# Optimization experiments

Measured on AMD Instinct MI355X. Metric: run time of the kernel, lower is better.

The kernel has to match this reference:

```python
"""Two layers of a bidirectional hybrid encoder trunk with parallel head groups.

Each layer: RMSNorm -> one combined input projection whose columns are split
among three token-mixer head groups that all read the same normalised input:
  A) bidirectional gated linear attention (GLA, chunked, low-rank per-key decay)
  B) bidirectional HGRN2 gated linear recurrence with state expansion and a
     learned per-layer forget-gate lower bound that grows with depth
  C) multi-head latent attention (low-rank q / kv latents, decoupled rotary key)
The three group outputs are concatenated over head groups and mapped by one
output projection, then a residual add; then RMSNorm -> SwiGLU FFN -> residual.
A final RMSNorm closes the trunk.

Inputs:  x (BATCH, SEQ, D_MODEL) float32, positions (BATCH, SEQ) int32, weights.
Output:  (BATCH, SEQ, D_MODEL).
"""
import jax, jax.numpy as jnp
from jax import lax
import numpy as np

D_MODEL = 2048
BATCH = 2
SEQ = 16384
DEPTH = 2

GLA_HEADS = 4
GLA_DK = 64
GLA_DV = 128
GLA_GATE_RANK = 16
GLA_GATE_TEMP = 16.0
HGRN_HEADS = 4
HGRN_DK = 128
HGRN_DV = 128
MLA_HEADS = 8
MLA_Q_RANK = 512
MLA_KV_RANK = 512
MLA_NOPE = 128
MLA_ROPE = 64
MLA_DV = 128
ROPE_THETA = 10000.0
GLA_WIDTH = GLA_HEADS * GLA_DV
HGRN_WIDTH = HGRN_HEADS * HGRN_DV
MLA_WIDTH = MLA_HEADS * MLA_DV
MIX_WIDTH = GLA_WIDTH + HGRN_WIDTH + MLA_WIDTH
IN_SPLITS = (
    GLA_HEADS * GLA_DK,
    GLA_HEADS * GLA_DK,
    GLA_WIDTH,
    GLA_GATE_RANK,
    GLA_GATE_RANK,
    GLA_WIDTH,
    HGRN_HEADS * HGRN_DK,
    HGRN_HEADS * HGRN_DK,
    HGRN_HEADS * HGRN_DK,
    HGRN_WIDTH,
    HGRN_WIDTH,
    MLA_Q_RANK,
    MLA_KV_RANK,
    MLA_ROPE,
)
D_IN = sum(IN_SPLITS)
D_FF = ((8 * D_MODEL // 3 + 255) // 256) * 256
CHUNK = 64
Q_BLOCK = 128
EPS = 1e-6


def rmsnorm(x, g):
    xf = x.astype(jnp.float32)
    y = xf * lax.rsqrt(jnp.mean(xf * xf, axis=-1, keepdims=True) + EPS) * g.astype(jnp.float32)
    return y.astype(x.dtype)


def to_heads(a, n_heads):
    b, t, _ = a.shape
    return a.reshape(b, t, n_heads, -1).transpose(0, 2, 1, 3).astype(jnp.float32)


def chunk_gated_scan(q, k, v, log_g):
    """S_t = diag(exp(log_g_t)) S_{t-1} + k_t^T v_t ; o_t = q_t S_t, chunkwise.
    q, k, log_g: (B, H, T, dk); v: (B, H, T, dv); float32."""
    b, h, t, dk = q.shape
    dv = v.shape[-1]
    n = t // CHUNK

    def to_chunks(a):
        return a.reshape(b, h, n, CHUNK, a.shape[-1]).transpose(2, 0, 1, 3, 4)

    qc, kc, vc = to_chunks(q), to_chunks(k), to_chunks(v)
    gc = jnp.cumsum(to_chunks(log_g), axis=3)
    mask = jnp.tril(jnp.ones((CHUNK, CHUNK), dtype=bool))

    def step(state, inp):
        q_, k_, v_, g_ = inp
        diff = g_[:, :, :, None, :] - g_[:, :, None, :, :]
        decay = jnp.exp(jnp.where(mask[:, :, None], diff, -jnp.inf))
        att = jnp.einsum('bhid,bhjd,bhijd->bhij', q_, k_, decay)
        o = (jnp.einsum('bhij,bhjv->bhiv', att, v_)
             + jnp.einsum('bhid,bhdv->bhiv', q_ * jnp.exp(g_), state))
        g_last = g_[:, :, -1:, :]
        k_dec = k_ * jnp.exp(g_last - g_)
        state = (state * jnp.exp(g_last[:, :, 0, :])[..., None]
                 + jnp.einsum('bhjd,bhjv->bhdv', k_dec, v_))
        return state, o

    s0 = jnp.zeros((b, h, dk, dv), jnp.float32)
    _, o = lax.scan(step, s0, (qc, kc, vc, gc))
    return o.transpose(1, 2, 0, 3, 4).reshape(b, h, t, dv)


def bidir_gated(q, k_f, k_b, v, lg_f, lg_b):
    def flip(a):
        return jnp.flip(a, axis=2)
    o_f = chunk_gated_scan(q, k_f, v, lg_f)
    o_b = flip(chunk_gated_scan(flip(q), flip(k_b), flip(v), flip(lg_b)))
    return o_f + o_b


def gated_out_norm(o, u_g, gain, n_heads):
    b, h, t, dv = o.shape
    o = o.transpose(0, 2, 1, 3)
    g = u_g.astype(jnp.float32).reshape(b, t, h, dv)
    return (rmsnorm(o, gain) * jax.nn.silu(g)).reshape(b, t, h * dv)


def gla_mixer(u_q, u_k, u_v, u_af, u_ab, u_g, gate_up, gate_bias, out_norm):
    q = to_heads(u_q, GLA_HEADS) * (GLA_DK ** -0.5)
    k = to_heads(u_k, GLA_HEADS)
    v = to_heads(u_v, GLA_HEADS)

    def log_decay(u_a, d):
        z = u_a.astype(jnp.float32) @ gate_up[d].astype(jnp.float32) + gate_bias[d].astype(jnp.float32)
        return to_heads(jax.nn.log_sigmoid(z) / GLA_GATE_TEMP, GLA_HEADS)

    o = bidir_gated(q, k, k, v, log_decay(u_af, 0), log_decay(u_ab, 1))
    return gated_out_norm(o, u_g, out_norm, GLA_HEADS).astype(u_q.dtype)


def hgrn2_mixer(u_q, u_ff, u_fb, u_i, u_g, lower_bound, out_norm):
    q = to_heads(jax.nn.silu(u_q.astype(jnp.float32)), HGRN_HEADS)
    v = to_heads(u_i, HGRN_HEADS)

    def gates(u_f, lb):
        z = to_heads(u_f, HGRN_HEADS)
        lb = lb.reshape(1, HGRN_HEADS, 1, HGRN_DK)
        key = (1.0 - lb) * jax.nn.sigmoid(-z)
        log_f = jnp.logaddexp(jnp.log(lb), jnp.log1p(-lb) + jax.nn.log_sigmoid(z))
        return key, log_f

    k_f, lf_f = gates(u_ff, lower_bound[0])
    k_b, lf_b = gates(u_fb, lower_bound[1])
    o = bidir_gated(q, k_f, k_b, v, lf_f, lf_b)
    return gated_out_norm(o, u_g, out_norm, HGRN_HEADS).astype(u_q.dtype)


def rope(x, cos, sin):
    x1, x2 = jnp.split(x, 2, axis=-1)
    return jnp.concatenate([x1 * cos - x2 * sin, x2 * cos + x1 * sin], axis=-1)


def mla_mixer(u_cq, u_ckv, u_kr, cos, sin, qa_norm, w_qb, kva_norm, w_kvb):
    b, t, _ = u_cq.shape
    dqk = MLA_NOPE + MLA_ROPE
    q = (rmsnorm(u_cq, qa_norm) @ w_qb).reshape(b, t, MLA_HEADS, dqk)
    q_rope = rope(q[..., MLA_NOPE:], cos[:, :, None, :], sin[:, :, None, :])
    q = jnp.concatenate([q[..., :MLA_NOPE], q_rope], axis=-1)
    kv = (rmsnorm(u_ckv, kva_norm) @ w_kvb).reshape(b, t, MLA_HEADS, MLA_NOPE + MLA_DV)
    k_rope = rope(u_kr, cos, sin)
    k = jnp.concatenate(
        [kv[..., :MLA_NOPE], jnp.broadcast_to(k_rope[:, :, None, :], (b, t, MLA_HEADS, MLA_ROPE))], axis=-1)
    kh = k.transpose(0, 2, 1, 3)
    vh = kv[..., MLA_NOPE:].transpose(0, 2, 1, 3)
    scale = dqk ** -0.5
    nb = t // Q_BLOCK
    qb = q.reshape(b, nb, Q_BLOCK, MLA_HEADS, dqk).transpose(1, 0, 3, 2, 4)

    def attend(qi):
        s = jnp.einsum('bhqd,bhkd->bhqk', qi, kh).astype(jnp.float32) * scale
        p = jax.nn.softmax(s, axis=-1).astype(vh.dtype)
        return jnp.einsum('bhqk,bhkd->bhqd', p, vh)

    o = lax.map(attend, qb)
    return o.transpose(1, 0, 3, 2, 4).reshape(b, t, MLA_WIDTH)


def swiglu(h, w1, w3, w2):
    return (jax.nn.silu(h @ w1) * (h @ w3)) @ w2


def setup_inputs(seed: int = 0) -> dict:
    key = jax.random.key(seed)
    ks = jax.random.split(key, 20)
    f32 = jnp.float32

    def nrm(k, shape, fan_in):
        return jax.random.normal(k, shape, f32) * (fan_in ** -0.5)

    def gain(k, shape):
        return 1.0 + 0.02 * jax.random.normal(k, shape, f32)

    x = jax.random.normal(ks[0], (BATCH, SEQ, D_MODEL), f32)
    offsets = jax.random.randint(ks[1], (BATCH, 1), 0, 4096)
    positions = (jnp.arange(SEQ, dtype=jnp.int32)[None, :] + offsets).astype(jnp.int32)
    return {
        "x": x,
        "positions": positions,
        "w_in": nrm(ks[2], (DEPTH, D_MODEL, D_IN), D_MODEL),
        "gla_gate_up": nrm(ks[3], (DEPTH, 2, GLA_GATE_RANK, GLA_HEADS * GLA_DK), GLA_GATE_RANK),
        "gla_gate_bias": 0.1 * jax.random.normal(ks[4], (DEPTH, 2, GLA_HEADS * GLA_DK), f32),
        "gla_out_norm": gain(ks[5], (DEPTH, GLA_DV)),
        "hgrn_lb_logits": 0.5 * jax.random.normal(ks[6], (2, DEPTH, HGRN_HEADS * HGRN_DK), f32),
        "hgrn_out_norm": gain(ks[7], (DEPTH, HGRN_DV)),
        "mla_qa_norm": gain(ks[8], (DEPTH, MLA_Q_RANK)),
        "mla_w_qb": nrm(ks[9], (DEPTH, MLA_Q_RANK, MLA_HEADS * (MLA_NOPE + MLA_ROPE)), MLA_Q_RANK),
        "mla_kva_norm": gain(ks[10], (DEPTH, MLA_KV_RANK)),
        "mla_w_kvb": nrm(ks[11], (DEPTH, MLA_KV_RANK, MLA_HEADS * (MLA_NOPE + MLA_DV)), MLA_KV_RANK),
        "w_out": nrm(ks[12], (DEPTH, MIX_WIDTH, D_MODEL), MIX_WIDTH),
        "norm_mix": gain(ks[13], (DEPTH, D_MODEL)),
        "norm_ffn": gain(ks[14], (DEPTH, D_MODEL)),
        "ffn_w1": nrm(ks[15], (DEPTH, D_MODEL, D_FF), D_MODEL),
        "ffn_w3": nrm(ks[16], (DEPTH, D_MODEL, D_FF), D_MODEL),
        "ffn_w2": nrm(ks[17], (DEPTH, D_FF, D_MODEL), D_FF),
        "norm_final": gain(ks[18], (D_MODEL,)),
    }


def reference(x, positions, w_in, gla_gate_up, gla_gate_bias, gla_out_norm, hgrn_lb_logits,
              hgrn_out_norm, mla_qa_norm, mla_w_qb, mla_kva_norm, mla_w_kvb, w_out,
              norm_mix, norm_ffn, ffn_w1, ffn_w3, ffn_w2, norm_final):
    inv_freq = 1.0 / (ROPE_THETA ** (jnp.arange(0, MLA_ROPE, 2, dtype=jnp.float32) / MLA_ROPE))
    ang = positions.astype(jnp.float32)[..., None] * inv_freq
    cos = jnp.cos(ang).astype(x.dtype)
    sin = jnp.sin(ang).astype(x.dtype)
    lb_cum = jnp.cumsum(jax.nn.softmax(hgrn_lb_logits.astype(jnp.float32), axis=1), axis=1)
    lower_bounds = lb_cum - lb_cum[:, :1]
    split_idx = np.cumsum(IN_SPLITS)[:-1].tolist()

    h = x
    for l in range(DEPTH):
        u = rmsnorm(h, norm_mix[l]) @ w_in[l]
        (gq, gk, gv, gaf, gab, gg, hq, hff, hfb, hi, hg, cq, ckv, kr) = jnp.split(u, split_idx, axis=-1)
        y_gla = gla_mixer(gq, gk, gv, gaf, gab, gg, gla_gate_up[l], gla_gate_bias[l], gla_out_norm[l])
        y_hgrn = hgrn2_mixer(hq, hff, hfb, hi, hg, lower_bounds[:, l], hgrn_out_norm[l])
        y_mla = mla_mixer(cq, ckv, kr, cos, sin, mla_qa_norm[l], mla_w_qb[l], mla_kva_norm[l], mla_w_kvb[l])
        mixed = jnp.concatenate([y_gla, y_hgrn, y_mla.astype(h.dtype)], axis=-1)
        h = h + mixed @ w_out[l]
        h = h + swiglu(rmsnorm(h, norm_ffn[l]), ffn_w1[l], ffn_w3[l], ffn_w2[l])
    return rmsnorm(h, norm_final)
```

## Files before the change

### kernel.hip

```cpp
#include <hip/hip_runtime.h>
#include <hip/hip_cooperative_groups.h>
#include <cstdint>
#include <cstdio>
namespace cg = cooperative_groups;
#ifndef PROBE_GEMM_REP
#define PROBE_GEMM_REP 1
#endif
#ifndef PROBE_SCAN_REP
#define PROBE_SCAN_REP 1
#endif
#ifndef PROBE_CVT_REP
#define PROBE_CVT_REP 1
#endif
#ifndef PROBE_ATT_REP
#define PROBE_ATT_REP 1
#endif
#ifndef PH_ATT
#define PH_ATT 1
#endif
#ifndef PH_S1
#define PH_S1 1
#endif
#ifndef PH_S2
#define PH_S2 1
#endif
#ifndef PH_S3
#define PH_S3 1
#endif
#ifndef PH_GEMM
#define PH_GEMM 63
#endif
#ifndef PH_MISC
#define PH_MISC 1
#endif

#define LAS __attribute__((address_space(3)))
typedef unsigned short bf16_t;
typedef short bf16x8 __attribute__((ext_vector_type(8)));
typedef short s16x4 __attribute__((ext_vector_type(4)));
typedef float f32x2 __attribute__((ext_vector_type(2)));
typedef float f32x4 __attribute__((ext_vector_type(4)));
typedef float f32x16 __attribute__((ext_vector_type(16)));
typedef unsigned u32x2 __attribute__((ext_vector_type(2)));
typedef unsigned u32x4 __attribute__((ext_vector_type(4)));

constexpr int NB = 2, T = 16384, M = NB * T, DM = 2048, DIN = 5216, DINP = 5376, DFF = 5632, DEPTH = 2;
constexpr int C_GQ = 0, C_GK = 256, C_GV = 512, C_GAF = 1024, C_GAB = 1040, C_GG = 1056, C_HQ = 1568, C_HFF = 2080, C_HFB = 2592, C_HI = 3104, C_HG = 3616,
              C_CQ = 4128, C_CKV = 4640, C_KR = 5152;
constexpr float EPS = 1e-6f;
constexpr int NCH = T / 64;
constexpr size_t MiB = 1048576;
constexpr size_t WS_WIN = 0, WS_WQB = 21 * MiB, WS_WKVB = WS_WQB + 3 * MiB / 2, WS_WOUT = WS_WKVB + 2 * MiB, WS_W13 = WS_WOUT + 8 * MiB, WS_W2 = WS_W13 + 44 * MiB;
constexpr size_t WS_XN = 99 * MiB, WS_U = 227 * MiB, WS_Q = 563 * MiB, WS_KN = 659 * MiB, WS_V = 723 * MiB, WS_KR = 787 * MiB, WS_SG = 791 * MiB, WS_SH = 855 * MiB,
                 WS_DG = 983 * MiB, WS_DH = 984 * MiB, WS_COS = 986 * MiB, WS_SIN = 990 * MiB, WS_LB = 994 * MiB, WS_BAR = 995 * MiB, WS_END = 996 * MiB, WS_HID = WS_U;
static_assert(WS_W2 + 22 * MiB <= WS_XN, "weights");
constexpr int LDS_BYTES = 131072;

struct KArgs { const void* in[19]; float* out; unsigned char* ws; };

__device__ __forceinline__ float bf2f(unsigned v) { return __uint_as_float(v << 16); }
__device__ __forceinline__ unsigned f2bf(float f) { unsigned u = __float_as_uint(f); return (u + 0x7fffu + ((u >> 16) & 1u)) >> 16; }
__device__ __forceinline__ unsigned pk2(float lo, float hi) { return f2bf(lo) | (f2bf(hi) << 16); }
typedef __bf16 bf16x2_t __attribute__((ext_vector_type(2)));
__device__ __forceinline__ unsigned cvt_pk_bf16(float lo, float hi) { f32x2 v = {lo, hi}; bf16x2_t b = __builtin_convertvector(v, bf16x2_t); return __builtin_bit_cast(unsigned, b); }
__device__ __forceinline__ float wave_sum(float v) {
#pragma unroll
    for (int o = 1; o < 64; o <<= 1) v += __shfl_xor(v, o);
    return v;
}
__device__ __forceinline__ unsigned char* opq(unsigned char* q) { asm volatile("" : "+s"(q)); return q; }
__device__ __forceinline__ int opaque_tid() { int t = threadIdx.x; asm volatile("" : "+v"(t)); return t; }
#define DBGF(ws_, cond_, bit_) do { if (cond_) atomicOr((unsigned*)((ws_) + WS_BAR) + 32, (unsigned)(bit_)); } while (0)
__device__ __forceinline__ bool badf(float v) { return !(fabsf(v) < 1e30f); }
__device__ __forceinline__ float sigmoid_(float z) { return 1.f / (1.f + __expf(-z)); }
__device__ __forceinline__ float silu_(float z) { return z * sigmoid_(z); }
__device__ __forceinline__ float logsigmoid_(float z) { return fminf(z, 0.f) - log1pf(__expf(-fabsf(z))); }
__device__ __forceinline__ void unpack8(bf16x8 v, float* f) {
#pragma unroll
    for (int e = 0; e < 8; ++e) f[e] = bf2f((unsigned)(unsigned short)v[e]);
}
__device__ __forceinline__ bf16x8 pack8(const float* f) {
    u32x4 w = {cvt_pk_bf16(f[0], f[1]), cvt_pk_bf16(f[2], f[3]), cvt_pk_bf16(f[4], f[5]), cvt_pk_bf16(f[6], f[7])};
    return __builtin_bit_cast(bf16x8, w);
}

namespace pg8 {
#define PG8_LAS __attribute__((address_space(3)))
// ... 105 lines not shown
            }
        }
        if constexpr (ALIGN_EPI) { if (wr == 0) PG8_BAR; }
        if constexpr (!Epi::AFTER_DRAIN) { E(acc, cur, wr, wc, fr, fq); S.done(cur); }
        if (!has_next) break;
#pragma unroll
        for (int a = 0; a < 2; ++a)
#pragma unroll
            for (int b = 0; b < 2; ++b)
#pragma unroll
                for (int m = 0; m < 4; ++m)
#pragma unroll
                    for (int n = 0; n < 2; ++n) acc[a][b][m][n] = (f32x4){0.f, 0.f, 0.f, 0.f};
        cur = nxt; cA = nA; cB = nB; ++ui;
        if constexpr (ALIGN_EPI) { if (wr == 1) PG8_BAR; }
    }
    PG8_WAIT_V(0);
    if constexpr (!ALIGN_EPI) { if (wr == 0) PG8_BAR; }
    PG8_BAR;
    if constexpr (Epi::AFTER_DRAIN) { E.fused(acc, cur, wr, wc, fr, fq, lds, wid, lane); S.done(cur); }
#undef PG8_SA
#undef PG8_SB
#undef PG8_STAGE
#undef PG8_LDA
#undef PG8_LDB
#undef PG8_MMA
#undef PG8_WAIT_V
#undef PG8_WAIT_L
#undef PG8_BAR
#undef PG8_SCHED
}
struct EpiU {
    static constexpr bool PERM = true, AFTER_DRAIN = false;
    bf16_t* O; int ldc;
    __device__ __forceinline__ void operator()(const f32x4 (&acc)[2][2][4][2], const Unit& u, int wr, int wc, int fr, int fq) const {
        const int row0 = u.pm * BM + wr * 64 + fr, col0 = u.pn * BM + wc * 32 + 8 * fq;
#pragma unroll
        for (int ai = 0; ai < 2; ++ai)
#pragma unroll
            for (int m = 0; m < 4; ++m) { bf16_t* rowp = O + (size_t)(row0 + ai * HALF + m * 16) * ldc + col0;
#pragma unroll
                for (int bj = 0; bj < 2; ++bj) { const f32x4 v0 = acc[ai][bj][m][0], v1 = acc[ai][bj][m][1];
                    u32x4 w; w.x = cvt_pk_bf16(v0[0], v0[1]); w.y = cvt_pk_bf16(v0[2], v0[3]); w.z = cvt_pk_bf16(v1[0], v1[1]); w.w = cvt_pk_bf16(v1[2], v1[3]);
                    *(u32x4*)(rowp + bj * HALF) = w; } }
    }
};
struct EpiQ {
    static constexpr bool PERM = true, AFTER_DRAIN = false;
    bf16_t* Q; const float* cs; const float* sn;
    __device__ __forceinline__ void operator()(const f32x4 (&acc)[2][2][4][2], const Unit& u, int wr, int wc, int fr, int fq) const {
        const int row0 = u.pm * BM + wr * 64 + fr;
#pragma unroll
        for (int ai = 0; ai < 2; ++ai)
#pragma unroll
            for (int m = 0; m < 4; ++m) { const int row = row0 + ai * HALF + m * 16, b = row / T, t = row % T;
#pragma unroll
                for (int bj = 0; bj < 2; ++bj) { const int c = u.pn * BM + bj * HALF + wc * 32 + 8 * fq, hh = c / 192, e = c % 192;
                    const f32x4 v0 = acc[ai][bj][m][0], v1 = acc[ai][bj][m][1];
                    float vals[8] = {v0[0], v0[1], v0[2], v0[3], v1[0], v1[1], v1[2], v1[3]};
                    if (e >= 128) { const int i0 = (e - 128) >> 1; const f32x4 cc = *(const f32x4*)(cs + (size_t)row * 32 + i0), ss = *(const f32x4*)(sn + (size_t)row * 32 + i0);
#pragma unroll
                        for (int p = 0; p < 4; ++p) { const float x1 = vals[2 * p], x2 = vals[2 * p + 1]; vals[2 * p] = x1 * cc[p] - x2 * ss[p]; vals[2 * p + 1] = x2 * cc[p] + x1 * ss[p]; } }
                    u32x4 w; w.x = cvt_pk_bf16(vals[0], vals[1]); w.y = cvt_pk_bf16(vals[2], vals[3]); w.z = cvt_pk_bf16(vals[4], vals[5]); w.w = cvt_pk_bf16(vals[6], vals[7]);
                    *(u32x4*)(Q + ((size_t)(b * 8 + hh) * T + t) * 192 + e) = w; } }
    }
};
struct EpiKV {
    static constexpr bool PERM = true, AFTER_DRAIN = false;
    bf16_t* KN; bf16_t* V;
    __device__ __forceinline__ void operator()(const f32x4 (&acc)[2][2][4][2], const Unit& u, int wr, int wc, int fr, int fq) const {
        const int row0 = u.pm * BM + wr * 64 + fr, e = wc * 32 + 8 * fq;
#pragma unroll
        for (int ai = 0; ai < 2; ++ai)
#pragma unroll
            for (int m = 0; m < 4; ++m) { const int row = row0 + ai * HALF + m * 16, b = row / T, t = row % T;
                const size_t off = ((size_t)(b * 8 + u.pn) * T + t) * 128 + e;
#pragma unroll
                for (int bj = 0; bj < 2; ++bj) { const f32x4 v0 = acc[ai][bj][m][0], v1 = acc[ai][bj][m][1];
                    u32x4 w; w.x = cvt_pk_bf16(v0[0], v0[1]); w.y = cvt_pk_bf16(v0[2], v0[3]); w.z = cvt_pk_bf16(v1[0], v1[1]); w.w = cvt_pk_bf16(v1[2], v1[3]);
                    *(u32x4*)((bj ? V : KN) + off) = w; } }
    }
};
struct EpiSwi {
    static constexpr bool PERM = false, AFTER_DRAIN = false;
    bf16_t* H;
    __device__ __forceinline__ void operator()(const f32x4 (&acc)[2][2][4][2], const Unit& u, int wr, int wc, int fr, int fq) const {
        const int row0 = u.pm * BM + wr * 64 + fr;
#pragma unroll
        for (int ai = 0; ai < 2; ++ai)
#pragma unroll
            for (int m = 0; m < 4; ++m) { bf16_t* rowp = H + (size_t)(row0 + ai * HALF + m * 16) * DFF;
#pragma unroll
                for (int bj = 0; bj < 2; ++bj) { const f32x4 a = acc[ai][bj][m][0], g = acc[ai][bj][m][1];
                    const int col = 16 * (8 * u.pn + 4 * bj + wc) + 4 * fq;
                    u32x2 w; w.x = cvt_pk_bf16(silu_(a[0]) * g[0], silu_(a[1]) * g[1]); w.y = cvt_pk_bf16(silu_(a[2]) * g[2], silu_(a[3]) * g[3]);
                    *(u32x2*)(rowp + col) = w; } }
    }
};
struct EpiRes {
    static constexpr bool PERM = false, AFTER_DRAIN = false;
    const float* base; float* out;
    __device__ __forceinline__ void operator()(const f32x4 (&acc)[2][2][4][2], const Unit& u, int wr, int wc, int fr, int fq) const {
        const int row0 = u.pm * BM + wr * 64 + fr, col0 = u.pn * BM + wc * 32 + 4 * fq;
#pragma unroll
        for (int ai = 0; ai < 2; ++ai)
#pragma unroll
            for (int m = 0; m < 4; ++m) { const size_t off = (size_t)(row0 + ai * HALF + m * 16) * DM + col0;
#pragma unroll
                for (int bj = 0; bj < 2; ++bj)
#pragma unroll
                    for (int n = 0; n < 2; ++n) { const f32x4 bs = *(const f32x4*)(base + off + bj * HALF + n * 16); *(f32x4*)(out + off + bj * HALF + n * 16) = bs + acc[ai][bj][m][n]; } }
    }
};

}
namespace att {
constexpr int KVBLK = 64;
constexpr float SCALE = 0.07216878364870322f;
constexpr float THR = 8.f;
constexpr int SHM_V = KVBLK * 128 * 2, SHM_K = KVBLK * 192 * 2;
#ifndef ATT_SDEPTH
#define ATT_SDEPTH 1
#endif
constexpr int SDEPTH = ATT_SDEPTH;
#define KSWZ(row, colB) ((row) * 384 + ((colB) ^ (((row) & 7) << 4)))
#define SBAR() __builtin_amdgcn_sched_barrier(0)
__device__ __forceinline__ int crow(int r, int hi) { return (r & 3) + 8 * (r >> 2) + 4 * hi; }
__device__ __forceinline__ unsigned cvtpk(float lo, float hi) { return cvt_pk_bf16(lo, hi); }
__device__ __forceinline__ void partialSM(f32x16& p0, f32x16& p1, float& m_reg, float& mn, float& alpha) {
  constexpr float C = SCALE * 1.4426950408889634f;
  float pmax = p0[0];
#pragma unroll
  for (int r = 1; r < 16; ++r) pmax = fmaxf(pmax, p0[r]);
#pragma unroll
  for (int r = 0; r < 16; ++r) pmax = fmaxf(pmax, p1[r]);
  { auto rr = __builtin_amdgcn_permlane32_swap(__float_as_uint(pmax), __float_as_uint(pmax), false, false);
    pmax = fmaxf(__uint_as_float(rr[0]), __uint_as_float(rr[1])); }
  if (__builtin_expect(__all(pmax - m_reg <= THR / SCALE), 1)) { mn = m_reg; alpha = 1.f; }
  else { mn = fmaxf(m_reg, pmax); alpha = __builtin_amdgcn_exp2f((m_reg - mn) * C); m_reg = mn; }
  float mnC = -mn * C;
#pragma unroll
  for (int r = 0; r < 16; ++r) p0[r] = fmaf(p0[r], C, mnC);
#pragma unroll
  for (int r = 0; r < 16; ++r) p1[r] = fmaf(p1[r], C, mnC);
// ... 326 lines not shown
    for (int it = 0; it < 4; ++it)
#pragma unroll
        for (int r = 0; r < 4; ++r) { float s = o[it][r] * o[it][r]; s += __shfl_xor(s, 1); s += __shfl_xor(s, 2); s += __shfl_xor(s, 4); s += __shfl_xor(s, 8);
            if (fr == 0) RSQ[wid * 64 + it * 16 + fq * 4 + r] = s; }
    __syncthreads();
    const float gain = ((const float*)a.in[TYPE ? 7 : 5])[l * 128 + wid * 16 + fr];
    bf16_t* mix = (bf16_t*)(wsb + WS_XN);
#pragma unroll
    for (int it = 0; it < 4; ++it)
#pragma unroll
        for (int r = 0; r < 4; ++r) { const int i = it * 16 + fq * 4 + r; float s = 0.f;
#pragma unroll
            for (int w = 0; w < 8; ++w) s += RSQ[w * 64 + i];
            const float rstd = rsqrtf(s * (1.f / 128.f) + EPS);
            const float gt = bf2f(u[(tok0 + i) * DINP + (TYPE ? C_HG : C_GG) + h * 128 + wid * 16 + fr]);
            const float yv = o[it][r] * rstd * gain * silu_(gt);
            mix[(tok0 + i) * DM + (TYPE ? 512 : 0) + h * 128 + wid * 16 + fr] = (bf16_t)f2bf(yv); }
}
}
__device__ __forceinline__ void rmsnorm_rows_bf16(const float* src, const float* gain, bf16_t* dst) {
    const int tid = opaque_tid(), lane = tid & 63, gw = blockIdx.x * 8 + (tid >> 6), ngw = gridDim.x * 8;
    for (int m = gw; m < M; m += ngw) {
        const f32x4* xr = (const f32x4*)(src + (size_t)m * DM) + lane;
        f32x4 v[8]; float s = 0.f;
#pragma unroll
        for (int j = 0; j < 8; ++j) { v[j] = xr[64 * j]; s += (v[j][0] * v[j][0] + v[j][1] * v[j][1]) + (v[j][2] * v[j][2] + v[j][3] * v[j][3]); }
        const float rstd = rsqrtf(wave_sum(s) * (1.f / DM) + EPS);
        u32x2* o8 = (u32x2*)(dst + (size_t)m * DM) + lane;
#pragma unroll
        for (int j = 0; j < 8; ++j) { const f32x4 g = ((const f32x4*)gain)[lane + 64 * j];
            u32x2 w; w.x = cvt_pk_bf16(v[j][0] * rstd * g[0], v[j][1] * rstd * g[1]); w.y = cvt_pk_bf16(v[j][2] * rstd * g[2], v[j][3] * rstd * g[3]); o8[64 * j] = w; }
    }
}
__device__ __forceinline__ void rmsnorm_rows_f32_inplace(float* buf, const float* gain) {
    const int tid = opaque_tid(), lane = tid & 63, gw = blockIdx.x * 8 + (tid >> 6), ngw = gridDim.x * 8;
    for (int m = gw; m < M; m += ngw) {
        f32x4* xr = (f32x4*)(buf + (size_t)m * DM) + lane;
        f32x4 v[8]; float s = 0.f;
#pragma unroll
        for (int j = 0; j < 8; ++j) { v[j] = xr[64 * j]; s += (v[j][0] * v[j][0] + v[j][1] * v[j][1]) + (v[j][2] * v[j][2] + v[j][3] * v[j][3]); }
        const float rstd = rsqrtf(wave_sum(s) * (1.f / DM) + EPS);
#pragma unroll
        for (int j = 0; j < 8; ++j) { const f32x4 g = ((const f32x4*)gain)[lane + 64 * j]; xr[64 * j] = v[j] * rstd * g; }
    }
}
__device__ __forceinline__ void convert_weights(const KArgs& a, int l, LAS unsigned char* lds) {
    unsigned char* const wsb = opq(a.ws);
    const int tid = opaque_tid();
    LAS float* tile = (LAS float*)lds;
    constexpr int I_IN = 32 * 84, I_QB = 8 * 24, I_KVB = 8 * 32, I_OUT = 32 * 32, I_13 = 32 * 176, I_2 = 88 * 32, NIT = I_IN + I_QB + I_KVB + I_OUT + I_13 + I_2;
    for (int it = blockIdx.x; it < NIT; it += gridDim.x) {
        int r = it, mode = 0, N, K, nkt; const float* w0; const float* w1 = nullptr; bf16_t* WT;
        if (r < I_IN) { w0 = (const float*)a.in[2] + (size_t)l * DM * DIN; N = DIN; K = DM; nkt = 32; WT = (bf16_t*)(wsb + WS_WIN); }
        else if ((r -= I_IN) < I_QB) { w0 = (const float*)a.in[9] + (size_t)l * 512 * 1536; N = 1536; K = 512; nkt = 8; mode = 1; WT = (bf16_t*)(wsb + WS_WQB); }
        else if ((r -= I_QB) < I_KVB) { w0 = (const float*)a.in[11] + (size_t)l * 512 * 2048; N = 2048; K = 512; nkt = 8; WT = (bf16_t*)(wsb + WS_WKVB); }
        else if ((r -= I_KVB) < I_OUT) { w0 = (const float*)a.in[12] + (size_t)l * DM * DM; N = DM; K = DM; nkt = 32; WT = (bf16_t*)(wsb + WS_WOUT); }
        else if ((r -= I_OUT) < I_13) { w0 = (const float*)a.in[15] + (size_t)l * DM * DFF; w1 = (const float*)a.in[16] + (size_t)l * DM * DFF; N = DFF; K = DM; nkt = 32; mode = 2; WT = (bf16_t*)(wsb + WS_W13); }
        else { r -= I_13; w0 = (const float*)a.in[17] + (size_t)l * DFF * DM; N = DM; K = DFF; nkt = 88; WT = (bf16_t*)(wsb + WS_W2); }
        const int kt = r % nkt, rt = r / nkt, r0 = rt * 64, k0 = kt * 64;
        __syncthreads();
        if (mode == 1) {
#pragma unroll
            for (int e = 0; e < 8; ++e) { const int idx = tid + 512 * e, rl = idx & 63, kl = idx >> 6, rr = r0 + rl, k = k0 + kl;
                const int hh = rr / 192, ee = rr % 192; const int col = ee < 128 ? hh * 192 + ee : hh * 192 + 128 + ((ee - 128) & 1) * 32 + ((ee - 128) >> 1);
                tile[kl * 65 + rl] = w0[(size_t)k * N + col]; }
        } else {
#pragma unroll
            for (int e = 0; e < 2; ++e) { const int idx = tid + 512 * e, r4 = (idx & 15) * 4, kl = idx >> 4, rr = r0 + r4, k = k0 + kl;
                f32x4 v = {0.f, 0.f, 0.f, 0.f};
                if (mode == 0) { if (rr < N) v = *(const f32x4*)(w0 + (size_t)k * N + rr); }
                else { const int g = rr >> 5, n = (rr >> 4) & 1, i = rr & 15; v = *(const f32x4*)((n ? w1 : w0) + (size_t)k * N + 16 * g + i); }
                tile[kl * 65 + r4] = v[0]; tile[kl * 65 + r4 + 1] = v[1]; tile[kl * 65 + r4 + 2] = v[2]; tile[kl * 65 + r4 + 3] = v[3]; }
        }
        __syncthreads();
        { const int k8 = tid & 7, rl = tid >> 3;
          u32x4 w; w.x = pk2(tile[(8 * k8 + 0) * 65 + rl], tile[(8 * k8 + 1) * 65 + rl]); w.y = pk2(tile[(8 * k8 + 2) * 65 + rl], tile[(8 * k8 + 3) * 65 + rl]);
          w.z = pk2(tile[(8 * k8 + 4) * 65 + rl], tile[(8 * k8 + 5) * 65 + rl]); w.w = pk2(tile[(8 * k8 + 6) * 65 + rl], tile[(8 * k8 + 7) * 65 + rl]);
          *(u32x4*)(WT + (size_t)(r0 + rl) * K + k0 + 8 * k8) = w; }
    }
    __syncthreads();
}
__device__ __forceinline__ void tables_phase(const KArgs& a) {
    unsigned char* const wsb = opq(a.ws);
    const int tid = opaque_tid();
    const int* pos = (const int*)a.in[1];
    float* cs = (float*)(wsb + WS_COS); float* sn = (float*)(wsb + WS_SIN);
    const int gt = blockIdx.x * 512 + tid, ngt = gridDim.x * 512;
    for (int idx = gt; idx < M * 32; idx += ngt) { const int tok = idx >> 5, i = idx & 31;
        const float inv = 1.0f / exp2f((float)(2 * i) * (1.f / 64.f) * 13.287712379549449f);
        const float ang = (float)pos[tok] * inv;
        double rev = (double)ang * 0.15915494309189535; rev -= rint(rev);
        const float f = (float)rev;
        cs[idx] = __builtin_amdgcn_cosf(f); sn[idx] = __builtin_amdgcn_sinf(f); }
    if (blockIdx.x == 0) { const float* lg = (const float*)a.in[6]; float* lb = (float*)(wsb + WS_LB);
        for (int p = tid; p < 2 * 512; p += 512) { const int dir = p >> 9, c = p & 511;
            float mx = -1e30f;
#pragma unroll
            for (int l = 0; l < DEPTH; ++l) mx = fmaxf(mx, lg[(dir * DEPTH + l) * 512 + c]);
            float den = 0.f;
#pragma unroll
            for (int l = 0; l < DEPTH; ++l) den += __expf(lg[(dir * DEPTH + l) * 512 + c] - mx);
            float cum = 0.f;
#pragma unroll
            for (int l = 0; l < DEPTH; ++l) { if (l > 0) cum += __expf(lg[(dir * DEPTH + l) * 512 + c] - mx) / den; lb[(dir * DEPTH + l) * 512 + c] = cum; } } }
// ... 18 lines not shown
        if (lane < 32) { const float x1 = bf2f(ur[C_KR + lane]), x2 = bf2f(ur[C_KR + 32 + lane]), c = cs[(size_t)tok * 32 + lane], s = sn[(size_t)tok * 32 + lane];
            *(unsigned*)(kr + (size_t)tok * 64 + 2 * lane) = pk2(x1 * c - x2 * s, x2 * c + x1 * s); }
    }
}

__device__ __forceinline__ void grid_barrier(unsigned* bar, unsigned nblk, unsigned& epoch) {
    __builtin_amdgcn_fence(__ATOMIC_RELEASE, "agent");
    asm volatile("s_waitcnt vmcnt(0) lgkmcnt(0)" ::: "memory");
    __syncthreads();
    epoch += nblk;
    if (threadIdx.x == 0) {
        __hip_atomic_fetch_add(bar, 1u, __ATOMIC_RELEASE, __HIP_MEMORY_SCOPE_AGENT);
        while (__hip_atomic_load(bar, __ATOMIC_ACQUIRE, __HIP_MEMORY_SCOPE_AGENT) < epoch) __builtin_amdgcn_s_sleep(2);
    }
    __syncthreads();
    __builtin_amdgcn_fence(__ATOMIC_ACQUIRE, "agent");
}
__global__ void __launch_bounds__(512, 2) mega_fwd(KArgs a) {
    extern __shared__ __attribute__((aligned(16))) unsigned char smem[];
    cg::grid_group grid = cg::this_grid();
    LAS unsigned char* lds = (LAS unsigned char*)smem;
    const int G = gridDim.x, bx = blockIdx.x;
    const float* x = (const float*)a.in[0];
    unsigned epoch = 0; unsigned* const gbar = (unsigned*)(a.ws + WS_BAR);
#define GBAR() grid_barrier(gbar, (unsigned)G, epoch)

#if PH_MISC
    tables_phase(a);
    convert_weights(a, 0, lds);
#if PROBE_CVT_REP > 1
    convert_weights(a, 0, lds);
#endif
#endif
    rmsnorm_rows_bf16(x, (const float*)a.in[13], (bf16_t*)(opq(a.ws) + WS_XN));
    grid.sync();
    GBAR();
#pragma unroll 1
    for (int l = 0; l < DEPTH; ++l) {
        if (l > 0) {
#if PH_MISC
            convert_weights(a, l, lds);
#if PROBE_CVT_REP > 1
            convert_weights(a, l, lds);
#endif
#endif
            rmsnorm_rows_bf16(a.out, (const float*)a.in[13] + l * DM, (bf16_t*)(opq(a.ws) + WS_XN));
            GBAR();
        }
        { pg8::Gemm g{(const bf16_t*)(opq(a.ws) + WS_XN), (const bf16_t*)(opq(a.ws) + WS_WIN), M, DINP, DM, DM, DM}; pg8::StaticOrder S; S.init(M, DINP, G, bx);
          pg8::EpiU E{(bf16_t*)(opq(a.ws) + WS_U), DINP};
          __syncthreads(); if (PH_GEMM & 1) pg8::gemm_phase<pg8::EpiU, pg8::StaticOrder, true, true>(lds, g, S, E);
#if PROBE_GEMM_REP > 1
          __syncthreads(); if (PH_GEMM & 1) pg8::gemm_phase<pg8::EpiU, pg8::StaticOrder, true, true>(lds, g, S, E);
#endif
 }
        GBAR();
#if PH_MISC
        mla_prep(a, l);
#endif
#if PH_S1
        for (int it = bx; it < 4096; it += G) scan::pass1_item<1>(a, l, it, lds);
        for (int it = bx; it < 4096; it += G) scan::pass1_item<0>(a, l, it, lds);
#if PROBE_SCAN_REP > 1
        for (int it = bx; it < 4096; it += G) scan::pass1_item<1>(a, l, it, lds);
        for (int it = bx; it < 4096; it += G) scan::pass1_item<0>(a, l, it, lds);
#endif
#endif
        GBAR();
#if PH_S2
        for (int t = bx * 512 + opaque_tid(); t < 131072; t += G * 512) scan::pass2_triple(a, t);
#endif
        { pg8::Gemm g{(const bf16_t*)(opq(a.ws) + WS_U) + C_CQ, (const bf16_t*)(opq(a.ws) + WS_WQB), M, 1536, 512, DINP, 512}; pg8::StaticOrder S; S.init(M, 1536, G, bx);
          pg8::EpiQ E{(bf16_t*)(opq(a.ws) + WS_Q), (const float*)(opq(a.ws) + WS_COS), (const float*)(opq(a.ws) + WS_SIN)};
          __syncthreads(); if (PH_GEMM & 2) pg8::gemm_phase<pg8::EpiQ, pg8::StaticOrder, true, true>(lds, g, S, E);
#if PROBE_GEMM_REP > 1
          __syncthreads(); if (PH_GEMM & 2) pg8::gemm_phase<pg8::EpiQ, pg8::StaticOrder, true, true>(lds, g, S, E);
#endif
 }
        { pg8::Gemm g{(const bf16_t*)(opq(a.ws) + WS_U) + C_CKV, (const bf16_t*)(opq(a.ws) + WS_WKVB), M, 2048, 512, DINP, 512}; pg8::StaticOrder S; S.init(M, 2048, G, bx);
          pg8::EpiKV E{(bf16_t*)(opq(a.ws) + WS_KN), (bf16_t*)(opq(a.ws) + WS_V)};
          __syncthreads(); if (PH_GEMM & 4) pg8::gemm_phase<pg8::EpiKV, pg8::StaticOrder, true, true>(lds, g, S, E);
#if PROBE_GEMM_REP > 1
          __syncthreads(); if (PH_GEMM & 4) pg8::gemm_phase<pg8::EpiKV, pg8::StaticOrder, true, true>(lds, g, S, E);
#endif
 }
        GBAR();
        { const bool x8 = (G % 8) == 0; const int xcd = bx & 7, slot = bx >> 3, nslot = G >> 3;
          for (int pr = 0; pr < (x8 ? 2 : 16); ++pr) { const int p = x8 ? xcd + 8 * pr : pr, b = p >> 3, h = p & 7;
            for (int qb = x8 ? slot : bx; qb < 64; qb += x8 ? nslot : G) {
              const bf16_t* Qb = (const bf16_t*)(opq(a.ws) + WS_Q) + ((size_t)(b * 8 + h) * T + (size_t)qb * 256) * 192;
              const bf16_t* Kn = (const bf16_t*)(opq(a.ws) + WS_KN) + (size_t)(b * 8 + h) * T * 128;
              const bf16_t* Kr = (const bf16_t*)(opq(a.ws) + WS_KR) + (size_t)b * T * 64;
              const bf16_t* Vh = (const bf16_t*)(opq(a.ws) + WS_V) + (size_t)(b * 8 + h) * T * 128;
              bf16_t* Ob = (bf16_t*)(opq(a.ws) + WS_XN) + ((size_t)b * T + (size_t)qb * 256) * DM + 1024 + h * 128;
#if PH_ATT
              for (int rep_ = 0; rep_ < PROBE_ATT_REP; ++rep_) att::attn_unit(Qb, Kn, Kr, Vh, Ob, (char*)smem);
#else
              { const int t_ = opaque_tid(); bf16_t* zp = Ob + (size_t)(t_ >> 1) * DM + (t_ & 1) * 64; (void)Qb; (void)Kn; (void)Kr; (void)Vh;
                for (int z_ = 0; z_ < 8; ++z_) *(u32x4*)(zp + z_ * 8) = (u32x4){0u, 0u, 0u, 0u}; }
#endif
 } } }
#if PH_S3
        for (int it = bx; it < 2048; it += G) scan::pass3_item<1>(a, l, it, lds);
        for (int it = bx; it < 2048; it += G) scan::pass3_item<0>(a, l, it, lds);
#if PROBE_SCAN_REP > 1
        for (int it = bx; it < 2048; it += G) scan::pass3_item<1>(a, l, it, lds);
        for (int it = bx; it < 2048; it += G) scan::pass3_item<0>(a, l, it, lds);
#endif
#else
        { bf16_t* mz = (bf16_t*)(opq(a.ws) + WS_XN); for (size_t z_ = (size_t)bx * 512 + opaque_tid(); z_ < (size_t)M * 128; z_ += (size_t)G * 512) *(u32x4*)(mz + (z_ >> 7) * DM + (z_ & 127) * 8) = (u32x4){0u, 0u, 0u, 0u}; }
#endif
        GBAR();
        { pg8::Gemm g{(const bf16_t*)(opq(a.ws) + WS_XN), (const bf16_t*)(opq(a.ws) + WS_WOUT), M, DM, DM, DM, DM}; pg8::StaticOrder S; S.init(M, DM, G, bx);
          pg8::EpiRes E{l == 0 ? x : (const float*)a.out, a.out};
          __syncthreads(); if (PH_GEMM & 8) pg8::gemm_phase<pg8::EpiRes, pg8::StaticOrder, true, true>(lds, g, S, E); }
        GBAR();
        rmsnorm_rows_bf16(a.out, (const float*)a.in[14] + l * DM, (bf16_t*)(opq(a.ws) + WS_XN));
        GBAR();
        { pg8::Gemm g{(const bf16_t*)(opq(a.ws) + WS_XN), (const bf16_t*)(opq(a.ws) + WS_W13), M, 2 * DFF, DM, DM, DM}; pg8::StaticOrder S; S.init(M, 2 * DFF, G, bx);
          pg8::EpiSwi E{(bf16_t*)(opq(a.ws) + WS_HID)};
          __syncthreads(); if (PH_GEMM & 16) pg8::gemm_phase<pg8::EpiSwi, pg8::StaticOrder, true, true>(lds, g, S, E);
#if PROBE_GEMM_REP > 1
          __syncthreads(); if (PH_GEMM & 16) pg8::gemm_phase<pg8::EpiSwi, pg8::StaticOrder, true, true>(lds, g, S, E);
#endif
 }
        GBAR();
        { pg8::Gemm g{(const bf16_t*)(opq(a.ws) + WS_HID), (const bf16_t*)(opq(a.ws) + WS_W2), M, DM, DFF, DFF, DFF}; pg8::StaticOrder S; S.init(M, DM, G, bx);
          pg8::EpiRes E{(const float*)a.out, a.out};
          __syncthreads(); if (PH_GEMM & 32) pg8::gemm_phase<pg8::EpiRes, pg8::StaticOrder, true, true>(lds, g, S, E); }
        GBAR();
    }
    rmsnorm_rows_f32_inplace(a.out, (const float*)a.in[18]);
}

extern "C" void kernel_launch(void* const* d_in, const int* in_sizes, int n_in, void* d_out, int out_size, void* d_ws, size_t ws_size, hipStream_t stream) {
    static int grid = 0;
    if (grid == 0) {
        if (n_in != 19 || out_size != M * DM || ws_size < WS_END) { fprintf(stderr, "kernel_launch: unexpected shapes (n_in %d out %d ws %zu)\n", n_in, out_size, ws_size); grid = -1; return; }
        int dev = 0, cus = 0, per_cu = 0;
        hipGetDevice(&dev); hipDeviceGetAttribute(&cus, hipDeviceAttributeMultiprocessorCount, dev);
        if (hipFuncSetAttribute((const void*)mega_fwd, hipFuncAttributeMaxDynamicSharedMemorySize, LDS_BYTES) != hipSuccess) { fprintf(stderr, "kernel_launch: hipFuncSetAttribute failed\n"); grid = -1; return; }
        if (hipOccupancyMaxActiveBlocksPerMultiprocessor(&per_cu, (const void*)mega_fwd, 512, LDS_BYTES) != hipSuccess || per_cu < 1) { fprintf(stderr, "kernel_launch: occupancy query says %d\n", per_cu); per_cu = 1; }
        (void)hipGetLastError();
        grid = cus * (per_cu > 1 ? 1 : per_cu);
    }
    if (grid < 0) return;
    KArgs a{};
    for (int i = 0; i < 19; ++i) a.in[i] = d_in[i];
    a.out = (float*)d_out; a.ws = (unsigned char*)d_ws;
    if (hipMemsetAsync((char*)d_ws + WS_BAR, 0, 256, stream) != hipSuccess) { fprintf(stderr, "kernel_launch: memset failed\n"); return; }
    void* args[] = {&a};
    hipError_t e = hipLaunchCooperativeKernel((const void*)mega_fwd, dim3(grid), dim3(512), args, LDS_BYTES, stream);
    if (e != hipSuccess) fprintf(stderr, "kernel_launch: cooperative launch failed: %s (grid %d)\n", hipGetErrorString(e), grid);
}
```

Measured before the change: 15.90 ms.

## Fold RMSNorm into GEMM epilogues via row sum-of-squares and gain-scaled weights

Removes the standalone RMSNorm passes before the input projection and the FFN. The residual epilogues now also write a bf16 copy of the output and atomically accumulate per-row sums of squares. The following GEMM's epilogue rescales its accumulator by the rsqrt of that sum, and the norm gains are folded into the weights during conversion. This saves a full read and write of the activation and a grid barrier per norm. In exchange it adds atomics, an extra bf16 write per residual step, and a different rounding order, since un-normalised values are cast to bf16 before the matmul.

Measured after the change: 15.68 ms. About the same (-1.4%).

```diff
diff --git a/kernel.hip b/kernel.hip
--- a/kernel.hip
+++ b/kernel.hip
@@ -52,7 +52,7 @@
 constexpr size_t MiB = 1048576;
 constexpr size_t WS_WIN = 0, WS_WQB = 21 * MiB, WS_WKVB = WS_WQB + 3 * MiB / 2, WS_WOUT = WS_WKVB + 2 * MiB, WS_W13 = WS_WOUT + 8 * MiB, WS_W2 = WS_W13 + 44 * MiB;
 constexpr size_t WS_XN = 99 * MiB, WS_U = 227 * MiB, WS_Q = 563 * MiB, WS_KN = 659 * MiB, WS_V = 723 * MiB, WS_KR = 787 * MiB, WS_SG = 791 * MiB, WS_SH = 855 * MiB,
-                 WS_DG = 983 * MiB, WS_DH = 984 * MiB, WS_COS = 986 * MiB, WS_SIN = 990 * MiB, WS_LB = 994 * MiB, WS_BAR = 995 * MiB, WS_END = 996 * MiB, WS_HID = WS_U;
+                 WS_DG = 983 * MiB, WS_DH = 984 * MiB, WS_COS = 986 * MiB, WS_SIN = 990 * MiB, WS_LB = 994 * MiB, WS_BAR = 995 * MiB, WS_RSQ = WS_BAR + 4096, WS_END = 996 * MiB, WS_HB = WS_U, WS_HID = WS_U + 128 * MiB;
 static_assert(WS_W2 + 22 * MiB <= WS_XN, "weights");
 constexpr int LDS_BYTES = 131072;
 
@@ -224,15 +224,16 @@
 }
 struct EpiU {
     static constexpr bool PERM = true, AFTER_DRAIN = false;
-    bf16_t* O; int ldc;
+    bf16_t* O; int ldc; const float* rsq;
     __device__ __forceinline__ void operator()(const f32x4 (&acc)[2][2][4][2], const Unit& u, int wr, int wc, int fr, int fq) const {
         const int row0 = u.pm * BM + wr * 64 + fr, col0 = u.pn * BM + wc * 32 + 8 * fq;
 #pragma unroll
         for (int ai = 0; ai < 2; ++ai)
 #pragma unroll
             for (int m = 0; m < 4; ++m) { bf16_t* rowp = O + (size_t)(row0 + ai * HALF + m * 16) * ldc + col0;
-#pragma unroll
-                for (int bj = 0; bj < 2; ++bj) { const f32x4 v0 = acc[ai][bj][m][0], v1 = acc[ai][bj][m][1];
+                const float rs = rsqrtf(rsq[row0 + ai * HALF + m * 16] * (1.f / DM) + EPS);
+#pragma unroll
+                for (int bj = 0; bj < 2; ++bj) { const f32x4 v0 = acc[ai][bj][m][0] * rs, v1 = acc[ai][bj][m][1] * rs;
                     u32x4 w; w.x = cvt_pk_bf16(v0[0], v0[1]); w.y = cvt_pk_bf16(v0[2], v0[3]); w.z = cvt_pk_bf16(v1[0], v1[1]); w.w = cvt_pk_bf16(v1[2], v1[3]);
                     *(u32x4*)(rowp + bj * HALF) = w; } }
     }
@@ -275,15 +276,16 @@
 };
 struct EpiSwi {
     static constexpr bool PERM = false, AFTER_DRAIN = false;
-    bf16_t* H;
+    bf16_t* H; const float* rsq;
     __device__ __forceinline__ void operator()(const f32x4 (&acc)[2][2][4][2], const Unit& u, int wr, int wc, int fr, int fq) const {
         const int row0 = u.pm * BM + wr * 64 + fr;
 #pragma unroll
         for (int ai = 0; ai < 2; ++ai)
 #pragma unroll
             for (int m = 0; m < 4; ++m) { bf16_t* rowp = H + (size_t)(row0 + ai * HALF + m * 16) * DFF;
-#pragma unroll
-                for (int bj = 0; bj < 2; ++bj) { const f32x4 a = acc[ai][bj][m][0], g = acc[ai][bj][m][1];
+                const float rs = rsqrtf(rsq[row0 + ai * HALF + m * 16] * (1.f / DM) + EPS);
+#pragma unroll
+                for (int bj = 0; bj < 2; ++bj) { const f32x4 a = acc[ai][bj][m][0] * rs, g = acc[ai][bj][m][1] * rs;
                     const int col = 16 * (8 * u.pn + 4 * bj + wc) + 4 * fq;
                     u32x2 w; w.x = cvt_pk_bf16(silu_(a[0]) * g[0], silu_(a[1]) * g[1]); w.y = cvt_pk_bf16(silu_(a[2]) * g[2], silu_(a[3]) * g[3]);
                     *(u32x2*)(rowp + col) = w; } }
@@ -291,17 +293,22 @@
 };
 struct EpiRes {
     static constexpr bool PERM = false, AFTER_DRAIN = false;
-    const float* base; float* out;
+    const float* base; float* out; bf16_t* hb; float* rsq;
     __device__ __forceinline__ void operator()(const f32x4 (&acc)[2][2][4][2], const Unit& u, int wr, int wc, int fr, int fq) const {
         const int row0 = u.pm * BM + wr * 64 + fr, col0 = u.pn * BM + wc * 32 + 4 * fq;
 #pragma unroll
         for (int ai = 0; ai < 2; ++ai)
 #pragma unroll
-            for (int m = 0; m < 4; ++m) { const size_t off = (size_t)(row0 + ai * HALF + m * 16) * DM + col0;
+            for (int m = 0; m < 4; ++m) { const size_t off = (size_t)(row0 + ai * HALF + m * 16) * DM + col0; float ss = 0.f;
 #pragma unroll
                 for (int bj = 0; bj < 2; ++bj)
 #pragma unroll
-                    for (int n = 0; n < 2; ++n) { const f32x4 bs = *(const f32x4*)(base + off + bj * HALF + n * 16); *(f32x4*)(out + off + bj * HALF + n * 16) = bs + acc[ai][bj][m][n]; } }
+                    for (int n = 0; n < 2; ++n) { const f32x4 bs = *(const f32x4*)(base + off + bj * HALF + n * 16); const f32x4 o = bs + acc[ai][bj][m][n];
+                        *(f32x4*)(out + off + bj * HALF + n * 16) = o;
+                        u32x2 w; w.x = cvt_pk_bf16(o[0], o[1]); w.y = cvt_pk_bf16(o[2], o[3]); *(u32x2*)(hb + off + bj * HALF + n * 16) = w;
+                        ss += (o[0] * o[0] + o[1] * o[1]) + (o[2] * o[2] + o[3] * o[3]); }
+                ss += __shfl_xor(ss, 16); ss += __shfl_xor(ss, 32);
+                if (fq == 0) unsafeAtomicAdd(rsq + row0 + ai * HALF + m * 16, ss); }
     }
 };
 
@@ -694,6 +701,20 @@
             u32x2 w; w.x = cvt_pk_bf16(v[j][0] * rstd * g[0], v[j][1] * rstd * g[1]); w.y = cvt_pk_bf16(v[j][2] * rstd * g[2], v[j][3] * rstd * g[3]); o8[64 * j] = w; }
     }
 }
+__device__ __forceinline__ void cast_rows_bf16(const float* src, bf16_t* dst, float* rsq) {
+    const int tid = opaque_tid(), lane = tid & 63, gw = blockIdx.x * 8 + (tid >> 6), ngw = gridDim.x * 8;
+    for (int m = gw; m < M; m += ngw) {
+        const f32x4* xr = (const f32x4*)(src + (size_t)m * DM) + lane;
+        f32x4 v[8]; float s = 0.f;
+#pragma unroll
+        for (int j = 0; j < 8; ++j) { v[j] = xr[64 * j]; s += (v[j][0] * v[j][0] + v[j][1] * v[j][1]) + (v[j][2] * v[j][2] + v[j][3] * v[j][3]); }
+        s = wave_sum(s);
+        if (lane == 0) rsq[m] = s;
+        u32x2* o8 = (u32x2*)(dst + (size_t)m * DM) + lane;
+#pragma unroll
+        for (int j = 0; j < 8; ++j) { u32x2 w; w.x = cvt_pk_bf16(v[j][0], v[j][1]); w.y = cvt_pk_bf16(v[j][2], v[j][3]); o8[64 * j] = w; }
+    }
+}
 __device__ __forceinline__ void rmsnorm_rows_f32_inplace(float* buf, const float* gain) {
     const int tid = opaque_tid(), lane = tid & 63, gw = blockIdx.x * 8 + (tid >> 6), ngw = gridDim.x * 8;
     for (int m = gw; m < M; m += ngw) {
@@ -712,12 +733,12 @@
     LAS float* tile = (LAS float*)lds;
     constexpr int I_IN = 32 * 84, I_QB = 8 * 24, I_KVB = 8 * 32, I_OUT = 32 * 32, I_13 = 32 * 176, I_2 = 88 * 32, NIT = I_IN + I_QB + I_KVB + I_OUT + I_13 + I_2;
     for (int it = blockIdx.x; it < NIT; it += gridDim.x) {
-        int r = it, mode = 0, N, K, nkt; const float* w0; const float* w1 = nullptr; bf16_t* WT;
-        if (r < I_IN) { w0 = (const float*)a.in[2] + (size_t)l * DM * DIN; N = DIN; K = DM; nkt = 32; WT = (bf16_t*)(wsb + WS_WIN); }
+        int r = it, mode = 0, N, K, nkt; const float* w0; const float* w1 = nullptr; const float* gk = nullptr; bf16_t* WT;
+        if (r < I_IN) { w0 = (const float*)a.in[2] + (size_t)l * DM * DIN; N = DIN; K = DM; nkt = 32; gk = (const float*)a.in[13] + l * DM; WT = (bf16_t*)(wsb + WS_WIN); }
         else if ((r -= I_IN) < I_QB) { w0 = (const float*)a.in[9] + (size_t)l * 512 * 1536; N = 1536; K = 512; nkt = 8; mode = 1; WT = (bf16_t*)(wsb + WS_WQB); }
         else if ((r -= I_QB) < I_KVB) { w0 = (const float*)a.in[11] + (size_t)l * 512 * 2048; N = 2048; K = 512; nkt = 8; WT = (bf16_t*)(wsb + WS_WKVB); }
         else if ((r -= I_KVB) < I_OUT) { w0 = (const float*)a.in[12] + (size_t)l * DM * DM; N = DM; K = DM; nkt = 32; WT = (bf16_t*)(wsb + WS_WOUT); }
-        else if ((r -= I_OUT) < I_13) { w0 = (const float*)a.in[15] + (size_t)l * DM * DFF; w1 = (const float*)a.in[16] + (size_t)l * DM * DFF; N = DFF; K = DM; nkt = 32; mode = 2; WT = (bf16_t*)(wsb + WS_W13); }
+        else if ((r -= I_OUT) < I_13) { w0 = (const float*)a.in[15] + (size_t)l * DM * DFF; w1 = (const float*)a.in[16] + (size_t)l * DM * DFF; N = DFF; K = DM; nkt = 32; mode = 2; gk = (const float*)a.in[14] + l * DM; WT = (bf16_t*)(wsb + WS_W13); }
         else { r -= I_13; w0 = (const float*)a.in[17] + (size_t)l * DFF * DM; N = DM; K = DFF; nkt = 88; WT = (bf16_t*)(wsb + WS_W2); }
         const int kt = r % nkt, rt = r / nkt, r0 = rt * 64, k0 = kt * 64;
         __syncthreads();
@@ -732,6 +753,7 @@
                 f32x4 v = {0.f, 0.f, 0.f, 0.f};
                 if (mode == 0) { if (rr < N) v = *(const f32x4*)(w0 + (size_t)k * N + rr); }
                 else { const int g = rr >> 5, n = (rr >> 4) & 1, i = rr & 15; v = *(const f32x4*)((n ? w1 : w0) + (size_t)k * N + 16 * g + i); }
+                if (gk) v = v * gk[k];
                 tile[kl * 65 + r4] = v[0]; tile[kl * 65 + r4 + 1] = v[1]; tile[kl * 65 + r4 + 2] = v[2]; tile[kl * 65 + r4 + 3] = v[3]; }
         }
         __syncthreads();
@@ -816,7 +838,8 @@
     convert_weights(a, 0, lds);
 #endif
 #endif
-    rmsnorm_rows_bf16(x, (const float*)a.in[13], (bf16_t*)(opq(a.ws) + WS_XN));
+    { float* rz = (float*)(opq(a.ws) + WS_RSQ); for (int z_ = bx * 512 + opaque_tid(); z_ < 4 * M; z_ += G * 512) rz[z_] = 0.f; }
+    cast_rows_bf16(x, (bf16_t*)(opq(a.ws) + WS_XN), (float*)(opq(a.ws) + WS_RSQ) + 4 * M);
     grid.sync();
     GBAR();
 #pragma unroll 1
@@ -828,11 +851,10 @@
             convert_weights(a, l, lds);
 #endif
 #endif
-            rmsnorm_rows_bf16(a.out, (const float*)a.in[13] + l * DM, (bf16_t*)(opq(a.ws) + WS_XN));
             GBAR();
         }
         { pg8::Gemm g{(const bf16_t*)(opq(a.ws) + WS_XN), (const bf16_t*)(opq(a.ws) + WS_WIN), M, DINP, DM, DM, DM}; pg8::StaticOrder S; S.init(M, DINP, G, bx);
-          pg8::EpiU E{(bf16_t*)(opq(a.ws) + WS_U), DINP};
+          pg8::EpiU E{(bf16_t*)(opq(a.ws) + WS_U), DINP, (const float*)(opq(a.ws) + WS_RSQ) + (size_t)(l == 0 ? 4 : 2 + (l - 1)) * M};
           __syncthreads(); if (PH_GEMM & 1) pg8::gemm_phase<pg8::EpiU, pg8::StaticOrder, true, true>(lds, g, S, E);
 #if PROBE_GEMM_REP > 1
           __syncthreads(); if (PH_GEMM & 1) pg8::gemm_phase<pg8::EpiU, pg8::StaticOrder, true, true>(lds, g, S, E);
@@ -896,13 +918,11 @@
 #endif
         GBAR();
         { pg8::Gemm g{(const bf16_t*)(opq(a.ws) + WS_XN), (const bf16_t*)(opq(a.ws) + WS_WOUT), M, DM, DM, DM, DM}; pg8::StaticOrder S; S.init(M, DM, G, bx);
-          pg8::EpiRes E{l == 0 ? x : (const float*)a.out, a.out};
+          pg8::EpiRes E{l == 0 ? x : (const float*)a.out, a.out, (bf16_t*)(opq(a.ws) + WS_HB), (float*)(opq(a.ws) + WS_RSQ) + (size_t)l * M};
           __syncthreads(); if (PH_GEMM & 8) pg8::gemm_phase<pg8::EpiRes, pg8::StaticOrder, true, true>(lds, g, S, E); }
         GBAR();
-        rmsnorm_rows_bf16(a.out, (const float*)a.in[14] + l * DM, (bf16_t*)(opq(a.ws) + WS_XN));
-        GBAR();
-        { pg8::Gemm g{(const bf16_t*)(opq(a.ws) + WS_XN), (const bf16_t*)(opq(a.ws) + WS_W13), M, 2 * DFF, DM, DM, DM}; pg8::StaticOrder S; S.init(M, 2 * DFF, G, bx);
-          pg8::EpiSwi E{(bf16_t*)(opq(a.ws) + WS_HID)};
+        { pg8::Gemm g{(const bf16_t*)(opq(a.ws) + WS_HB), (const bf16_t*)(opq(a.ws) + WS_W13), M, 2 * DFF, DM, DM, DM}; pg8::StaticOrder S; S.init(M, 2 * DFF, G, bx);
+          pg8::EpiSwi E{(bf16_t*)(opq(a.ws) + WS_HID), (const float*)(opq(a.ws) + WS_RSQ) + (size_t)l * M};
           __syncthreads(); if (PH_GEMM & 16) pg8::gemm_phase<pg8::EpiSwi, pg8::StaticOrder, true, true>(lds, g, S, E);
 #if PROBE_GEMM_REP > 1
           __syncthreads(); if (PH_GEMM & 16) pg8::gemm_phase<pg8::EpiSwi, pg8::StaticOrder, true, true>(lds, g, S, E);
@@ -910,7 +930,7 @@
  }
         GBAR();
         { pg8::Gemm g{(const bf16_t*)(opq(a.ws) + WS_HID), (const bf16_t*)(opq(a.ws) + WS_W2), M, DM, DFF, DFF, DFF}; pg8::StaticOrder S; S.init(M, DM, G, bx);
-          pg8::EpiRes E{(const float*)a.out, a.out};
+          pg8::EpiRes E{(const float*)a.out, a.out, (bf16_t*)(opq(a.ws) + WS_XN), (float*)(opq(a.ws) + WS_RSQ) + (size_t)(2 + l) * M};
           __syncthreads(); if (PH_GEMM & 32) pg8::gemm_phase<pg8::EpiRes, pg8::StaticOrder, true, true>(lds, g, S, E); }
         GBAR();
     }
```
